# Optimization experiments

Hardware: AMD Instinct MI355X
Metric: run time of the kernel (lower is better)

The kernel has to match this reference:

```python
import math
import jax, jax.numpy as jnp
from jax import lax
import numpy as np

D_MODEL = 2048
BATCH = 4
SEQ = 4096
DEPTH = 2

CTX_LEN = 256
GRID_W = 64
NORM_EPS = 1e-6

HY_WIDTH = D_MODEL
HY_EMB = 33
HY_BANDS = (HY_EMB - 1) // 2
HY_FILTER_HIDDEN = 64
HY_FAST_DECAY_PCT = 0.3
HY_SLOW_DECAY_PCT = 1.5
HY_DECAY_TARGET = 1e-2

RET_HEADS = 8
RET_QK_DIM = D_MODEL // RET_HEADS
RET_V_DIM = 2 * D_MODEL // RET_HEADS
RET_QK_WIDTH = RET_HEADS * RET_QK_DIM
RET_V_WIDTH = RET_HEADS * RET_V_DIM
RET_CHUNK = 128
ROPE_BASE = 10000.0

SPLIT_SIZES = (RET_QK_WIDTH, RET_QK_WIDTH, RET_V_WIDTH, RET_V_WIDTH, 3 * HY_WIDTH, HY_WIDTH, 2 * D_MODEL)
IN_WIDTH = sum(SPLIT_SIZES)
ADA_WIDTH = 3 * D_MODEL


def rmsnorm(x, g):
    xf = x.astype(jnp.float32)
    y = xf * lax.rsqrt(jnp.mean(xf * xf, axis=-1, keepdims=True) + NORM_EPS)
    return (y * g.astype(jnp.float32)).astype(x.dtype)


def ada_modulation(cond, ada_w, ada_b):
    mod = jax.nn.silu(cond) @ ada_w + ada_b
    return jnp.split(mod, 3, axis=-1)


def short_conv(u, w, b):
    L = u.shape[1]
    up = jnp.pad(u, ((0, 0), (1, 1), (0, 0)))
    return up[:, 0:L] * w[0] + up[:, 1:L + 1] * w[1] + up[:, 2:L + 2] * w[2] + b


def hyena_filters(L, w1, b1, w2, b2, w3, b3, freq, w_out):
    t = jnp.linspace(0.0, 1.0, L, dtype=jnp.float32)[:, None]
    ang = 2.0 * math.pi * jnp.arange(L, dtype=jnp.float32)[:, None] / L
    f = jnp.linspace(1e-4, HY_BANDS - 1, HY_BANDS, dtype=jnp.float32)[None, :]
    z = jnp.concatenate([t, jnp.cos(f * ang), -jnp.sin(f * ang)], axis=-1).astype(w1.dtype)
    h = jnp.sin(freq * (z @ w1 + b1))
    h = jnp.sin(freq * (h @ w2 + b2))
    h = jnp.sin(freq * (h @ w3 + b3))
    h = (h @ w_out).astype(jnp.float32)
    max_decay = math.log(HY_DECAY_TARGET) / HY_FAST_DECAY_PCT
    min_decay = math.log(HY_DECAY_TARGET) / HY_SLOW_DECAY_PCT
    deltas = jnp.abs(jnp.linspace(min_decay, max_decay, HY_WIDTH, dtype=jnp.float32))
    window = jnp.exp(-t * deltas[None, :])
    return h[:, :HY_WIDTH] * window, h[:, HY_WIDTH:] * window


def fft_long_conv(u, hf, hb):
    L, C = hf.shape
    k = jnp.concatenate([hf, jnp.zeros((1, C), jnp.float32), hb[1:][::-1]], axis=0)
    kf = jnp.fft.rfft(k, n=2 * L, axis=0)
    uf = jnp.fft.rfft(u.astype(jnp.float32), n=2 * L, axis=1)
    y = jnp.fft.irfft(uf * kf[None], n=2 * L, axis=1)[:, :L]
    return y.astype(u.dtype)


def to_heads(u, d):
    B, L, _ = u.shape
    return u.reshape(B, L, RET_HEADS, d).transpose(0, 2, 1, 3).astype(jnp.float32)


def rotary_2d(u, row, col):
    dh = u.shape[-1]
    half, quarter = dh // 2, dh // 4
    inv = 1.0 / (ROPE_BASE ** (jnp.arange(quarter, dtype=jnp.float32) / quarter))

    def rot(part, pos):
        a = pos[:, None] * inv[None, :]
        cos, sin = jnp.cos(a), jnp.sin(a)
        p1, p2 = part[..., :quarter], part[..., quarter:]
        return jnp.concatenate([p1 * cos - p2 * sin, p1 * sin + p2 * cos], axis=-1)

    return jnp.concatenate([rot(u[..., :half], row), rot(u[..., half:], col)], axis=-1)


def retention_scan(q, k, v, log_gamma, s0):
    B, H, L, _ = q.shape
    dv = v.shape[-1]
    n = L // RET_CHUNK

    def chunks(u):
        return u.reshape(B, H, n, RET_CHUNK, u.shape[-1]).transpose(2, 0, 1, 3, 4)

    idx = jnp.arange(RET_CHUNK, dtype=jnp.float32)
    lg = log_gamma.astype(jnp.float32)[:, None]
    diff = idx[:, None] - idx[None, :]
    inner_decay = jnp.where(diff >= 0, jnp.exp(lg[:, :, None] * jnp.maximum(diff, 0.0)), 0.0)
    q_decay = jnp.exp(lg * (idx + 1.0))[:, :, None]
    k_decay = jnp.exp(lg * (RET_CHUNK - 1.0 - idx))[:, :, None]
    chunk_decay = jnp.exp(lg * RET_CHUNK)[:, :, None]

    def step(s, blk):
        qi, ki, vi = blk
        scores = jnp.einsum('bhqd,bhkd->bhqk', qi, ki) * inner_decay
        o = jnp.einsum('bhqk,bhkv->bhqv', scores, vi) + jnp.einsum('bhqd,bhdv->bhqv', qi * q_decay, s)
        s = s * chunk_decay + jnp.einsum('bhkd,bhkv->bhdv', ki * k_decay, vi)
        return s, o

    s, o = lax.scan(step, s0, (chunks(q), chunks(k), chunks(v)))
    return o.transpose(1, 2, 0, 3, 4).reshape(B, H, L, dv), s


def head_rmsnorm(o):
    return o * lax.rsqrt(jnp.mean(o * o, axis=-1, keepdims=True) + NORM_EPS)


def mixer(h, rope_pos, s0_f, s0_b, w_in, conv_w, conv_b, f_w1, f_b1, f_w2, f_b2, f_w3, f_b3,
          f_freq, f_wout, hy_bias, log_decay, w_hy_out, w_ret_out, w_o):
    B, L, _ = h.shape
    points = np.cumsum(SPLIT_SIZES)[:-1].tolist()
    q, k, v, ret_gate, hy_in, hy_gate, merge_gate = jnp.split(h @ w_in, points, axis=-1)

    hf, hb = hyena_filters(L, f_w1, f_b1, f_w2, f_b2, f_w3, f_b3, f_freq, f_wout)
    hv, hx0, hx1 = jnp.split(short_conv(hy_in, conv_w, conv_b), 3, axis=-1)
    hv = hv * hx1
    hv = fft_long_conv(hv, hf, hb) + hy_bias * hv
    hy_y = hv * hx0

    q = to_heads(q, RET_QK_DIM)
    k = to_heads(k, RET_QK_DIM) * (RET_QK_DIM ** -0.5)
    v = to_heads(v, RET_V_DIM)
    if rope_pos is not None:
        q = rotary_2d(q, rope_pos[0], rope_pos[1])
        k = rotary_2d(k, rope_pos[0], rope_pos[1])
    o_f, s_f = retention_scan(q, k, v, log_decay[0], s0_f)
    o_b, s_b = retention_scan(jnp.flip(q, 2), jnp.flip(k, 2), jnp.flip(v, 2), log_decay[1], s0_b)
    o = head_rmsnorm(o_f + jnp.flip(o_b, 2))
    ret_y = o.transpose(0, 2, 1, 3).reshape(B, L, RET_V_WIDTH).astype(h.dtype)

    g_hy, g_ret = jnp.split(merge_gate, 2, axis=-1)
    hy_out = (hy_y * jax.nn.silu(hy_gate)) @ w_hy_out
    ret_out = (ret_y * jax.nn.silu(ret_gate)) @ w_ret_out
    out = (jax.nn.sigmoid(g_hy) * hy_out + jax.nn.sigmoid(g_ret) * ret_out) @ w_o
    return out, s_f, s_b


def context_states(h_ctx, w_in, log_decay):
    kv = h_ctx @ w_in[:, RET_QK_WIDTH:2 * RET_QK_WIDTH + RET_V_WIDTH]
    k, v = jnp.split(kv, [RET_QK_WIDTH], axis=-1)
    k = to_heads(k, RET_QK_DIM) * (RET_QK_DIM ** -0.5)
    v = to_heads(v, RET_V_DIM)
    L = k.shape[2]
    pos = jnp.arange(L, dtype=jnp.float32)
    w_f = jnp.exp(log_decay[0][:, None] * (L - 1.0 - pos))
    w_b = jnp.exp(log_decay[1][:, None] * pos)
    s_f = jnp.einsum('bhld,hl,bhlv->bhdv', k, w_f, v)
    s_b = jnp.einsum('bhld,hl,bhlv->bhdv', k, w_b, v)
    return s_f, s_b


def setup_inputs(seed: int = 0) -> dict:
    key = jax.random.key(seed)
    ks = jax.random.split(key, 24)
    f32 = jnp.float32

    def nrm(k, shape, s):
        return jax.random.normal(k, shape, f32) * s

    base_decay = np.log(-np.log(1.0 - 2.0 ** (-5.0 - np.arange(RET_HEADS)))).astype(np.float32)
    return {
        "x": nrm(ks[0], (BATCH, SEQ, D_MODEL), 1.0),
        "c": nrm(ks[1], (BATCH, D_MODEL), 1.0),
        "ctx": nrm(ks[2], (BATCH, CTX_LEN, D_MODEL), 1.0),
        "c_ctx": nrm(ks[3], (D_MODEL,), 1.0),
        "ln_g": 1.0 + nrm(ks[4], (DEPTH, D_MODEL), 0.02),
        "ada_w": nrm(ks[5], (DEPTH, D_MODEL, ADA_WIDTH), 0.5 * D_MODEL ** -0.5),
        "ada_b": nrm(ks[6], (DEPTH, ADA_WIDTH), 0.02),
        "w_in": nrm(ks[7], (DEPTH, D_MODEL, IN_WIDTH), D_MODEL ** -0.5),
        "hy_conv_w": nrm(ks[8], (DEPTH, 3, 3 * HY_WIDTH), 3.0 ** -0.5),
        "hy_conv_b": nrm(ks[9], (DEPTH, 3 * HY_WIDTH), 0.02),
        "hy_filt_w1": nrm(ks[10], (DEPTH, HY_EMB, HY_FILTER_HIDDEN), HY_EMB ** -0.5),
        "hy_filt_b1": nrm(ks[11], (DEPTH, HY_FILTER_HIDDEN), 0.02),
        "hy_filt_w2": nrm(ks[12], (DEPTH, HY_FILTER_HIDDEN, HY_FILTER_HIDDEN), HY_FILTER_HIDDEN ** -0.5),
        "hy_filt_b2": nrm(ks[13], (DEPTH, HY_FILTER_HIDDEN), 0.02),
        "hy_filt_w3": nrm(ks[14], (DEPTH, HY_FILTER_HIDDEN, HY_FILTER_HIDDEN), HY_FILTER_HIDDEN ** -0.5),
        "hy_filt_b3": nrm(ks[15], (DEPTH, HY_FILTER_HIDDEN), 0.02),
        "hy_filt_freq": 1.0 + nrm(ks[16], (DEPTH, HY_FILTER_HIDDEN), 0.02),
        "hy_filt_wout": nrm(ks[17], (DEPTH, HY_FILTER_HIDDEN, 2 * HY_WIDTH), 0.2 * HY_FILTER_HIDDEN ** -0.5),
        "hy_bias": nrm(ks[18], (DEPTH, HY_WIDTH), 0.1),
        "ret_decay": jnp.asarray(base_decay)[None, None, :] + nrm(ks[19], (DEPTH, 2, RET_HEADS), 0.01),
        "w_hy_out": nrm(ks[20], (DEPTH, HY_WIDTH, D_MODEL), HY_WIDTH ** -0.5),
        "w_ret_out": nrm(ks[21], (DEPTH, RET_V_WIDTH, D_MODEL), RET_V_WIDTH ** -0.5),
        "w_o": nrm(ks[22], (DEPTH, D_MODEL, D_MODEL), D_MODEL ** -0.5),
        "final_g": 1.0 + nrm(ks[23], (D_MODEL,), 0.02),
    }


def reference(x, c, ctx, c_ctx, ln_g, ada_w, ada_b, w_in, hy_conv_w, hy_conv_b, hy_filt_w1,
              hy_filt_b1, hy_filt_w2, hy_filt_b2, hy_filt_w3, hy_filt_b3, hy_filt_freq,
              hy_filt_wout, hy_bias, ret_decay, w_hy_out, w_ret_out, w_o, final_g):
    B, L, _ = x.shape
    rows = L // GRID_W
    row = jnp.repeat(jnp.arange(rows, dtype=jnp.float32), GRID_W)
    col = jnp.tile(jnp.arange(GRID_W, dtype=jnp.float32), rows)
    zero_state = jnp.zeros((B, RET_HEADS, RET_QK_DIM, RET_V_DIM), jnp.float32)

    for i in range(DEPTH):
        log_decay = -jnp.exp(ret_decay[i].astype(jnp.float32))
        mixer_params = (w_in[i], hy_conv_w[i], hy_conv_b[i], hy_filt_w1[i], hy_filt_b1[i],
                        hy_filt_w2[i], hy_filt_b2[i], hy_filt_w3[i], hy_filt_b3[i],
                        hy_filt_freq[i], hy_filt_wout[i], hy_bias[i], log_decay,
                        w_hy_out[i], w_ret_out[i], w_o[i])

        sh_c, sc_c, g_c = ada_modulation(c_ctx[None, None, :], ada_w[i], ada_b[i])
        h_ctx = rmsnorm(ctx, ln_g[i]) * (1.0 + sc_c) + sh_c
        if i < DEPTH - 1:
            out_c, s_ctx_f, s_ctx_b = mixer(h_ctx, None, zero_state, zero_state, *mixer_params)
            ctx_next = ctx + g_c * out_c
        else:
            s_ctx_f, s_ctx_b = context_states(h_ctx, w_in[i], log_decay)
            ctx_next = ctx

        sh, sc, g = ada_modulation(c[:, None, :], ada_w[i], ada_b[i])
        h = rmsnorm(x, ln_g[i]) * (1.0 + sc) + sh
        out, _, _ = mixer(h, (row, col), s_ctx_f, s_ctx_b, *mixer_params)
        x = x + g * out
        ctx = ctx_next

    return rmsnorm(x, final_g)
```

## Files before the change

### kernel.hip

```cpp
#include <hip/hip_runtime.h>
#include <hip/hip_cooperative_groups.h>
#include <cstdio>
namespace cg = cooperative_groups;
#ifndef PROBE
#define PROBE 0
#endif

typedef unsigned short bf16_t;
typedef short bf16x8 __attribute__((ext_vector_type(8)));
typedef float f32x4 __attribute__((ext_vector_type(4)));
typedef float f32x16 __attribute__((ext_vector_type(16)));
typedef unsigned u32x4 __attribute__((ext_vector_type(4)));
typedef unsigned u32x2 __attribute__((ext_vector_type(2)));
typedef short s16x4 __attribute__((ext_vector_type(4)));
#define DI __device__ __forceinline__

DI int otid(int wid) { int t; asm volatile("v_mbcnt_lo_u32_b32 %0, -1, 0\n\tv_mbcnt_hi_u32_b32 %0, -1, %0" : "=v"(t)); return wid * 64 + t; }
DI float wsum(float v, int lane) {
#pragma unroll
  for (int o = 32; o > 0; o >>= 1) v += __int_as_float(__builtin_amdgcn_ds_bpermute((lane ^ o) << 2, __float_as_int(v)));
  return v; }
DI float bf2f(bf16_t u) { return __uint_as_float(((unsigned)u) << 16); }
typedef __bf16 bf16v2 __attribute__((ext_vector_type(2)));
typedef float f32v2 __attribute__((ext_vector_type(2)));
// ... 245 lines not shown
    const bool rope = (pn < 16) && (u.pm < 64);
    const float4* CS = (const float4*)(ws + OFF_CS) + (wc * 4 + fq) * 2;
#pragma unroll
    for (int ai = 0; ai < 2; ++ai)
#pragma unroll
      for (int m = 0; m < 4; ++m) { const int row = row0 + ai * 128 + m * 16; bf16_t* rowp = base + (size_t)row * ld + col0;
#pragma unroll
        for (int bj = 0; bj < 2; ++bj) { f32x4 v0 = acc[ai][bj][m][0], v1 = acc[ai][bj][m][1];
          if (rope) { const int t = row & 4095, pos = bj ? (t & 63) : (t >> 6); const float4 ca = CS[pos * 32], cb = CS[pos * 32 + 1];
            const f32x4 a = v0, b = v1;
            v0[0] = a[0] * ca.x - b[0] * ca.y; v1[0] = a[0] * ca.y + b[0] * ca.x; v0[1] = a[1] * ca.z - b[1] * ca.w; v1[1] = a[1] * ca.w + b[1] * ca.z;
            v0[2] = a[2] * cb.x - b[2] * cb.y; v1[2] = a[2] * cb.y + b[2] * cb.x; v0[3] = a[3] * cb.z - b[3] * cb.w; v1[3] = a[3] * cb.w + b[3] * cb.z; }
          u32x4 o; o[0] = pk2(v0[0], v0[1]); o[1] = pk2(v0[2], v0[3]); o[2] = pk2(v1[0], v1[1]); o[3] = pk2(v1[2], v1[3]);
          *(u32x4*)(rowp + bj * 128) = o; } }
  }
};
template <int SECOND> struct EpiG23 {
  static constexpr bool PERM = true, AFTER_DRAIN = false;
  unsigned char* ws;
  DI void operator()(const f32x4 (&acc)[2][2][4][2], const pg8::Unit& u, int wr, int wc, int fr, int fq) const {
    bf16_t* T1 = (bf16_t*)(ws + OFF_T1); const bf16_t* MG = (const bf16_t*)(ws + OFF_PMG) + (SECOND ? 2048 : 0);
    const int row0 = u.pm * 256 + wr * 64 + fr, col0 = u.pn * 256 + wc * 32 + 8 * fq;
#pragma unroll
    for (int ai = 0; ai < 2; ++ai)
#pragma unroll
      for (int m = 0; m < 4; ++m) { const size_t row = (size_t)(row0 + ai * 128 + m * 16);
#pragma unroll
        for (int bj = 0; bj < 2; ++bj) { const int col = col0 + bj * 128;
          const u32x4 g = *(const u32x4*)(MG + row * 4096 + col);
          const f32x4 v0 = acc[ai][bj][m][0], v1 = acc[ai][bj][m][1];
          float r[8];
          r[0] = sigmoidf_(lo2f(g[0])) * v0[0]; r[1] = sigmoidf_(hi2f(g[0])) * v0[1]; r[2] = sigmoidf_(lo2f(g[1])) * v0[2]; r[3] = sigmoidf_(hi2f(g[1])) * v0[3];
          r[4] = sigmoidf_(lo2f(g[2])) * v1[0]; r[5] = sigmoidf_(hi2f(g[2])) * v1[1]; r[6] = sigmoidf_(lo2f(g[3])) * v1[2]; r[7] = sigmoidf_(hi2f(g[3])) * v1[3];
          if (SECOND) { const u32x4 t = *(const u32x4*)(T1 + row * 2048 + col);
            r[0] += lo2f(t[0]); r[1] += hi2f(t[0]); r[2] += lo2f(t[1]); r[3] += hi2f(t[1]); r[4] += lo2f(t[2]); r[5] += hi2f(t[2]); r[6] += lo2f(t[3]); r[7] += hi2f(t[3]); }
          u32x4 o; o[0] = pk2(r[0], r[1]); o[1] = pk2(r[2], r[3]); o[2] = pk2(r[4], r[5]); o[3] = pk2(r[6], r[7]);
          *(u32x4*)(T1 + row * 2048 + col) = o; } }
  }
};
struct EpiG4 {
  static constexpr bool PERM = false, AFTER_DRAIN = false;
  const float* xin; const float* cin; float* xout; float* cout; const float* mod;
  DI void operator()(const f32x4 (&acc)[2][2][4][2], const pg8::Unit& u, int wr, int wc, int fr, int fq) const {
    const int row0 = u.pm * 256 + wr * 64 + fr, col0 = u.pn * 256 + wc * 32 + 4 * fq;
#pragma unroll
    for (int ai = 0; ai < 2; ++ai)
#pragma unroll
      for (int m = 0; m < 4; ++m) { const int row = row0 + ai * 128 + m * 16;
        const float* src; float* dst; const float* gate;
        if (row < NLAT) { src = xin + (size_t)row * 2048; dst = xout + (size_t)row * 2048; gate = mod + (row >> 12) * 6144 + 4096; }
        else { src = cin + (size_t)(row - NLAT) * 2048; dst = cout + (size_t)(row - NLAT) * 2048; gate = mod + 4 * 6144 + 4096; }
#pragma unroll
        for (int bj = 0; bj < 2; ++bj)
#pragma unroll
          for (int n = 0; n < 2; ++n) { const int col = col0 + bj * 128 + n * 16;
            const f32x4 xv = *(const f32x4*)(src + col), gv = *(const f32x4*)(gate + col);
            *(f32x4*)(dst + col) = xv + gv * acc[ai][bj][m][n]; } }
  }
};

__device__ void phase_mod(const Params& p, unsigned char* shm) {
  float* sc = (float*)shm; float* red = sc + 5 * 2048;
  const int tid = otid(p.wid);
  for (int i = tid; i < 5 * 2048; i += 512) { const int j = i >> 11, k = i & 2047; const float v = (j < 4) ? p.c[j * 2048 + k] : p.c_ctx[k]; sc[i] = v / (1.f + expf(-v)); }
  __syncthreads();
  { const int i = blockIdx.x * 512 + tid; if (i < 4096) { const int pos = i >> 6, j = i & 63; const float inv = 1.f / powf(10000.f, (float)j / 64.f); float sn, cn; sincosf((float)pos * inv, &sn, &cn); ((float2*)(p.ws + OFF_CS))[i] = make_float2(cn, sn); } }
  float* mod = (float*)(p.ws + OFF_MOD);
  const int cq = tid & 7, ks = tid >> 3;
  for (int it = blockIdx.x; it < 384; it += gridDim.x) {
    const int l = it / 192, nb = (it % 192) * 32;
    const float* W = p.ada_w + (size_t)l * 2048 * 6144 + nb + cq * 4;
    float acc[5][4];
#pragma unroll
    for (int j = 0; j < 5; ++j) { acc[j][0] = 0.f; acc[j][1] = 0.f; acc[j][2] = 0.f; acc[j][3] = 0.f; }
#pragma unroll 4
    for (int kk = 0; kk < 32; ++kk) { const int k = ks * 32 + kk; const float4 w = *(const float4*)(W + (size_t)k * 6144);
#pragma unroll
      for (int j = 0; j < 5; ++j) { const float s = sc[j * 2048 + k]; acc[j][0] += s * w.x; acc[j][1] += s * w.y; acc[j][2] += s * w.z; acc[j][3] += s * w.w; } }
#pragma unroll
    for (int j = 0; j < 5; ++j)
#pragma unroll
      for (int e = 0; e < 4; ++e) red[ks * 160 + j * 32 + cq * 4 + e] = acc[j][e];
    __syncthreads();
    if (tid < 160) { float s = 0.f; for (int q = 0; q < 64; ++q) s += red[q * 160 + tid]; const int j = tid >> 5, n = nb + (tid & 31); mod[(l * 5 + j) * 6144 + n] = s + p.ada_b[l * 6144 + n]; }
    __syncthreads();
  }
}

__device__ void cvt_group(int wid, const float* W, bf16_t* Wt, int K, int N, int k0, int n0, float scale, float* tile, bool perm) {
  const int tid = otid(wid);
  float4 v[8];
  int nsrc = n0 + (tid & 15) * 4;
  if (perm) { const int pc = (n0 & 255) + (tid & 15) * 4, r = pc & 127; nsrc = (n0 & ~255) + (pc & 128) + (r >> 3) * 4 + 64 * ((r >> 2) & 1); }
#pragma unroll
  for (int q = 0; q < 4; ++q)
#pragma unroll
    for (int rr = 0; rr < 2; ++rr) { const int k = (tid >> 4) + 32 * rr; v[q * 2 + rr] = *(const float4*)(W + (size_t)(k0 + q * 64 + k) * N + nsrc); }
#pragma unroll
  for (int q = 0; q < 4; ++q)
#pragma unroll
    for (int rr = 0; rr < 2; ++rr) { const int k = (tid >> 4) + 32 * rr, n = (tid & 15) * 4; float* t = tile + q * 4160 + k * 65 + n; const float4 x = v[q * 2 + rr]; t[0] = x.x; t[1] = x.y; t[2] = x.z; t[3] = x.w; }
  __syncthreads();
#pragma unroll
  for (int q = 0; q < 4; ++q) { const int n = tid >> 3, k8 = (tid & 7) * 8; const float* t = tile + q * 4160; u32x4 o;
#pragma unroll
    for (int e = 0; e < 4; ++e) o[e] = pk2(t[(k8 + 2 * e) * 65 + n] * scale, t[(k8 + 2 * e + 1) * 65 + n] * scale);
    *(u32x4*)(Wt + (size_t)(n0 + n) * K + k0 + q * 64 + k8) = o; }
  __syncthreads();
}
__device__ void phase_cvt(const Params& p, int l, unsigned char* shm) {
  float* tile = (float*)shm;
  for (int it = blockIdx.x; it < 4096; it += gridDim.x) {
    if (it < 3072) { const int kg = it & 7, n0 = (it >> 3) * 64;
      cvt_group(p.wid, p.w_in + (size_t)l * DM * INW, (bf16_t*)(p.ws + OFF_WTIN), DM, INW, kg * 256, n0, (n0 >= 2048 && n0 < 4096) ? 0.0625f : 1.f, tile, n0 < 4096); }
    else if (it < 3328) { const int e = it - 3072; cvt_group(p.wid, p.w_hy_out + (size_t)l * DM * DM, (bf16_t*)(p.ws + OFF_WTHY), DM, DM, (e & 7) * 256, (e >> 3) * 64, 1.f, tile, false); }
    else if (it < 3840) { const int e = it - 3328; cvt_group(p.wid, p.w_ret_out + (size_t)l * 4096 * DM, (bf16_t*)(p.ws + OFF_WTRET), 4096, DM, (e & 15) * 256, (e >> 4) * 64, 1.f, tile, false); }
    else { const int e = it - 3840; cvt_group(p.wid, p.w_o + (size_t)l * DM * DM, (bf16_t*)(p.ws + OFF_WTO), DM, DM, (e & 7) * 256, (e >> 3) * 64, 1.f, tile, false); }
  }
}

DI void filt_item(const Params& p, int l, int Ls, int T, bool isctx, unsigned char* shm) {
  float* z = (float*)shm; float* ha = z + 17 * 36; float* hb = ha + 17 * 64;
  const int tid = otid(p.wid);
  const float* w1 = p.fw1 + l * 33 * 64; const float* b1 = p.fb1 + l * 64; const float* w2 = p.fw2 + l * 4096; const float* b2 = p.fb2 + l * 64;
  const float* w3 = p.fw3 + l * 4096; const float* b3 = p.fb3 + l * 64; const float* fq = p.ffreq + l * 64; const float* wout = p.fwout + (size_t)l * 64 * 4096;
  float* w1s = z + 2816; float* w2s = w1s + 2112; float* w3s = w2s + 4096;
  { const float4 a0 = ((const float4*)w2)[tid], a1 = ((const float4*)w2)[tid + 512], b0 = ((const float4*)w3)[tid], b1 = ((const float4*)w3)[tid + 512];
    const float4 c0 = ((const float4*)w1)[tid]; float4 c1 = c0; if (tid < 16) c1 = ((const float4*)w1)[tid + 512];
    ((float4*)w2s)[tid] = a0; ((float4*)w2s)[tid + 512] = a1; ((float4*)w3s)[tid] = b0; ((float4*)w3s)[tid + 512] = b1; ((float4*)w1s)[tid] = c0; if (tid < 16) ((float4*)w1s)[tid + 512] = c1; }
  for (int i = tid; i < 17 * 33; i += 512) { const int pl = i / 33, f = i % 33; int pp = T * 16 + pl; if (pp > Ls - 1) pp = Ls - 1;
    float val;
    if (f == 0) val = (float)pp / (float)(Ls - 1);
    else { const int j = (f - 1) & 15; const float fj = 1e-4f + (float)j * ((15.f - 1e-4f) / 15.f); const float ang = 6.283185307179586f * (float)pp / (float)Ls; const float a = fj * ang; val = (f <= 16) ? cosf(a) : -sinf(a); }
    z[pl * 36 + f] = val; }
  __syncthreads();
  for (int idx = tid; idx < 17 * 16; idx += 512) { const int pl = idx >> 4, j0 = (idx & 15) * 4; float a[4] = {0.f, 0.f, 0.f, 0.f};
#pragma unroll 3
    for (int k = 0; k < 33; ++k) { const float v = z[pl * 36 + k]; const float4 w = *(const float4*)(w1s + k * 64 + j0); a[0] += v * w.x; a[1] += v * w.y; a[2] += v * w.z; a[3] += v * w.w; }
#pragma unroll
    for (int e = 0; e < 4; ++e) ha[pl * 64 + j0 + e] = sinf(fq[j0 + e] * (a[e] + b1[j0 + e])); }
  __syncthreads();
  for (int idx = tid; idx < 17 * 16; idx += 512) { const int pl = idx >> 4, j0 = (idx & 15) * 4; float a[4] = {0.f, 0.f, 0.f, 0.f};
#pragma unroll 4
    for (int k = 0; k < 64; ++k) { const float v = ha[pl * 64 + k]; const float4 w = *(const float4*)(w2s + k * 64 + j0); a[0] += v * w.x; a[1] += v * w.y; a[2] += v * w.z; a[3] += v * w.w; }
#pragma unroll
    for (int e = 0; e < 4; ++e) hb[pl * 64 + j0 + e] = sinf(fq[j0 + e] * (a[e] + b2[j0 + e])); }
  __syncthreads();
  for (int idx = tid; idx < 17 * 16; idx += 512) { const int pl = idx >> 4, j0 = (idx & 15) * 4; float a[4] = {0.f, 0.f, 0.f, 0.f};
#pragma unroll 4
    for (int k = 0; k < 64; ++k) { const float v = hb[pl * 64 + k]; const float4 w = *(const float4*)(w3s + k * 64 + j0); a[0] += v * w.x; a[1] += v * w.y; a[2] += v * w.z; a[3] += v * w.w; }
#pragma unroll
    for (int e = 0; e < 4; ++e) ha[pl * 64 + j0 + e] = sinf(fq[j0 + e] * (a[e] + b3[j0 + e])); }
  __syncthreads();
  const int c2 = tid * 8; const bool isb = c2 >= 2048; const int cb = c2 & 2047;
  const float mind = logf(0.01f) / 1.5f, maxd = logf(0.01f) / 0.3f;
  bf16_t* G = (bf16_t*)(p.ws + OFF_G + (size_t)l * G_LAYER); float* GC = (float*)(p.ws + OFF_GC);
  for (int pgh = 0; pgh < 4; ++pgh) {
    const int pg = pgh >> 1, c4 = c2 + (pgh & 1) * 4;
    const int plb = pg * 8 + (isb ? 0 : 1);
    float acc[8][4];
#pragma unroll
    for (int e = 0; e < 8; ++e) { acc[e][0] = 0.f; acc[e][1] = 0.f; acc[e][2] = 0.f; acc[e][3] = 0.f; }
#pragma unroll 8
    for (int k = 0; k < 64; ++k) { const float4 wa = *(const float4*)(wout + k * 4096 + c4);
#pragma unroll
      for (int e = 0; e < 8; ++e) { const float h = ha[(plb + e) * 64 + k]; acc[e][0] += h * wa.x; acc[e][1] += h * wa.y; acc[e][2] += h * wa.z; acc[e][3] += h * wa.w; } }
    const int pp0 = T * 16 + plb;
#pragma unroll
    for (int cc = 0; cc < 4; ++cc) { const int c = (c4 & 2047) + cc; const float delta = fabsf(mind + (float)c * ((maxd - mind) / 2047.f));
      float v[8];
#pragma unroll
      for (int e = 0; e < 8; ++e) { const int pp = pp0 + e; v[e] = (pp < Ls) ? acc[e][cc] * __expf(-((float)pp / (float)(Ls - 1)) * delta) : 0.f; }
      if (!isctx) {
        bf16_t* Gc = G + (size_t)c * GLEN;
        if (isb) {
          if (pp0 == 0) { for (int e = 1; e < 8; ++e) Gc[LOFF + e] = f2bf(v[e]); }
          else { u32x4 o; o[0] = pk2(v[0], v[1]); o[1] = pk2(v[2], v[3]); o[2] = pk2(v[4], v[5]); o[3] = pk2(v[6], v[7]); *(u32x4*)(Gc + LOFF + pp0) = o; }
        } else {
          u32x4 o; o[0] = pk2(v[7], v[6]); o[1] = pk2(v[5], v[4]); o[2] = pk2(v[3], v[2]); o[3] = pk2(v[1], v[0]); *(u32x4*)(Gc + LOFF - pp0 - 7) = o;
        }
      } else {
        float* Gc = GC + (size_t)c * 512;
#pragma unroll
        for (int e = 0; e < 8; ++e) { const int pp = pp0 + e; if (isb) { if (pp >= 1 && pp < Ls) Gc[256 - pp] = v[e]; } else { if (pp < Ls) Gc[256 + pp] = v[e]; } }
      }
    }
  }
  if (T == 0 && !isb) {
#pragma unroll 1
    for (int cc = 0; cc < 8; ++cc) { float a = 0.f;
#pragma unroll 4
      for (int k = 0; k < 64; ++k) a += ha[k] * wout[k * 4096 + c2 + cc];
      if (!isctx) G[(size_t)(cb + cc) * GLEN + LOFF] = f2bf(a); else GC[(size_t)(cb + cc) * 512 + 256] = a; }
  }
  __syncthreads();
}
__device__ void phase_filters(const Params& p, unsigned char* shm) {
  for (int it = blockIdx.x; it < 528; it += gridDim.x) { const bool ic = it >= 512; filt_item(p, ic ? 0 : (it >> 8), ic ? CTXL : SEQ, ic ? it - 512 : (it & 255), ic, shm); }
}

__device__ void phase_norm(const Params& p, int l) {
  const int lane = otid(p.wid) & 63, gw = blockIdx.x * 8 + (otid(p.wid) >> 6), nw = gridDim.x * 8;
  const float* mod = (const float*)(p.ws + OFF_MOD) + (size_t)l * 5 * 6144; const float* lng = p.ln_g + l * 2048;
  bf16_t* H = (bf16_t*)(p.ws + OFF_H);
  for (int r = gw; r < MT; r += nw) {
    const float* src; int j;
    if (r < NLAT) { src = (l == 0 ? p.x : p.out) + (size_t)r * 2048; j = r >> 12; }
    else { src = (l == 0 ? p.ctx : (const float*)(p.ws + OFF_CTXR)) + (size_t)(r - NLAT) * 2048; j = 4; }
    const float* sh = mod + j * 6144; const float* sc = sh + 2048;
    float4 v[8]; float ss = 0.f;
#pragma unroll
    for (int i = 0; i < 8; ++i) { v[i] = *(const float4*)(src + i * 256 + lane * 4); ss += v[i].x * v[i].x + v[i].y * v[i].y + v[i].z * v[i].z + v[i].w * v[i].w; }
    ss = wsum(ss, lane);
    const float rs = rsqrtf(ss * (1.f / 2048.f) + 1e-6f);
#pragma unroll
    for (int i = 0; i < 8; ++i) { const int col = i * 256 + lane * 4; const float4 g = *(const float4*)(lng + col), a = *(const float4*)(sc + col), b = *(const float4*)(sh + col);
      u32x2 o; o[0] = pk2(v[i].x * rs * g.x * (1.f + a.x) + b.x, v[i].y * rs * g.y * (1.f + a.y) + b.y); o[1] = pk2(v[i].z * rs * g.z * (1.f + a.z) + b.z, v[i].w * rs * g.w * (1.f + a.w) + b.w);
      *(u32x2*)(H + (size_t)r * 2048 + col) = o; }
  }
}
__device__ void phase_final(const Params& p) {
  const int lane = otid(p.wid) & 63, gw = blockIdx.x * 8 + (otid(p.wid) >> 6), nw = gridDim.x * 8;
  for (int r = gw; r < NLAT; r += nw) {
    float* src = p.out + (size_t)r * 2048; float4 v[8]; float ss = 0.f;
#pragma unroll
    for (int i = 0; i < 8; ++i) { v[i] = *(const float4*)(src + i * 256 + lane * 4); ss += v[i].x * v[i].x + v[i].y * v[i].y + v[i].z * v[i].z + v[i].w * v[i].w; }
    ss = wsum(ss, lane);
    const float rs = rsqrtf(ss * (1.f / 2048.f) + 1e-6f);
#pragma unroll
    for (int i = 0; i < 8; ++i) { const int col = i * 256 + lane * 4; const float4 g = *(const float4*)(p.final_g + col); float4 o; o.x = v[i].x * rs * g.x; o.y = v[i].y * rs * g.y; o.z = v[i].z * rs * g.z; o.w = v[i].w * rs * g.w; *(float4*)(src + col) = o; }
  }
}

DI void tok_tile(int tk, int& b, int& t0, bool& isctx) { if (tk < 256) { b = tk >> 6; t0 = (tk & 63) * 64; isctx = false; } else { b = (tk - 256) >> 2; t0 = ((tk - 256) & 3) * 64; isctx = true; } }
DI int tok_row(int b, int t, bool isctx) { return isctx ? NLAT + b * CTXL + t : b * SEQ + t; }

__device__ void phase_prep(const Params& p, int l, unsigned char* shm, int mask) {
  const int tid = otid(p.wid), lane = tid & 63;
  unsigned char* reg2 = shm + 32768;
  (void)lane;
  if (mask & 4) { float* in = (float*)reg2;
    bf16_t* ut = (bf16_t*)(reg2 + 3 * 66 * 64 * 4);
    const bf16_t* PHY = (const bf16_t*)(p.ws + OFF_PHY); bf16_t* HV = (bf16_t*)(p.ws + OFF_HV); bf16_t* HX0 = (bf16_t*)(p.ws + OFF_HX0);
    const float* cw = p.conv_w + (size_t)l * 3 * 6144; const float* cb = p.conv_b + (size_t)l * 6144;
    const int nit = ((l == 0) ? 272 : 256) * 32;
    u32x4 pre[4];
#define PC_DECODE(it_) const int tk = (it_) >> 5, c0 = ((it_) & 31) * 64; int b, t0; bool isctx; tok_tile(tk, b, t0, isctx); const int Ls = isctx ? CTXL : SEQ; const int row0 = tok_row(b, t0, isctx);
#define PC_LOAD(it_) do { PC_DECODE(it_) _Pragma("unroll") for (int e = 0; e < 4; ++e) { const int id = tid + 512 * e; const int pi = id / 528, rem = id % 528, rr = rem >> 3, pc = rem & 7; const int t = t0 - 1 + rr; \
        u32x4 v; v[0] = 0u; v[1] = 0u; v[2] = 0u; v[3] = 0u; if (id < 1584 && t >= 0 && t < Ls) v = *(const u32x4*)(PHY + (size_t)(row0 - 1 + rr) * 6144 + pi * 2048 + c0 + pc * 8); pre[e] = v; } } while (0)
    if ((int)blockIdx.x < nit) PC_LOAD((int)blockIdx.x);
    for (int it = blockIdx.x; it < nit; it += gridDim.x) {
      PC_DECODE(it) (void)Ls;
#pragma unroll
      for (int e = 0; e < 4; ++e) { const int id = tid + 512 * e; if (id < 1584) { const int pi = id / 528, rem = id % 528, rr = rem >> 3, pc = rem & 7; const u32x4 v = pre[e];
        float* d = in + (pi * 66 + rr) * 64 + pc * 8;
        *(float4*)d = make_float4(lo2f(v[0]), hi2f(v[0]), lo2f(v[1]), hi2f(v[1])); *(float4*)(d + 4) = make_float4(lo2f(v[2]), hi2f(v[2]), lo2f(v[3]), hi2f(v[3])); } }
      if (it + (int)gridDim.x < nit) PC_LOAD(it + (int)gridDim.x);
      __syncthreads();
      { const int cg8 = (tid & 7) * 8, tok = tid >> 3;
        float cv[3][8];
#pragma unroll
        for (int pi = 0; pi < 3; ++pi) { const float* wp = cw + pi * 2048 + c0 + cg8;
          const float4 ba = *(const float4*)(cb + pi * 2048 + c0 + cg8), bb = *(const float4*)(cb + pi * 2048 + c0 + cg8 + 4);
          cv[pi][0] = ba.x; cv[pi][1] = ba.y; cv[pi][2] = ba.z; cv[pi][3] = ba.w; cv[pi][4] = bb.x; cv[pi][5] = bb.y; cv[pi][6] = bb.z; cv[pi][7] = bb.w;
#pragma unroll
          for (int k = 0; k < 3; ++k) { const float4 wa = *(const float4*)(wp + k * 6144), wb = *(const float4*)(wp + k * 6144 + 4);
            const float* ip = in + (pi * 66 + tok + k) * 64 + cg8; const float4 xa = *(const float4*)ip, xb = *(const float4*)(ip + 4);
            cv[pi][0] += xa.x * wa.x; cv[pi][1] += xa.y * wa.y; cv[pi][2] += xa.z * wa.z; cv[pi][3] += xa.w * wa.w; cv[pi][4] += xb.x * wb.x; cv[pi][5] += xb.y * wb.y; cv[pi][6] += xb.z * wb.z; cv[pi][7] += xb.w * wb.w; } }
        u32x4 hvp, hxp;
#pragma unroll
        for (int e = 0; e < 4; ++e) { hvp[e] = pk2(cv[0][2 * e] * cv[2][2 * e], cv[0][2 * e + 1] * cv[2][2 * e + 1]); hxp[e] = pk2(cv[1][2 * e], cv[1][2 * e + 1]); }
        *(u32x4*)(HV + (size_t)(row0 + tok) * 2048 + c0 + cg8) = hvp; *(u32x4*)(HX0 + (size_t)(row0 + tok) * 2048 + c0 + cg8) = hxp;
#pragma unroll
        for (int e = 0; e < 4; ++e) { ut[(cg8 + 2 * e) * 66 + tok] = (bf16_t)(hvp[e] & 0xffffu); ut[(cg8 + 2 * e + 1) * 66 + tok] = (bf16_t)(hvp[e] >> 16); } }
      __syncthreads();
      { const int c = tid >> 3, pc = tid & 7; u32x4 o;
#pragma unroll
        for (int e = 0; e < 4; ++e) o[e] = (unsigned)ut[c * 66 + pc * 8 + 2 * e] | ((unsigned)ut[c * 66 + pc * 8 + 2 * e + 1] << 16);
        bf16_t* dst = isctx ? (bf16_t*)(p.ws + OFF_UTC) + ((size_t)(c0 + c) * NB + b) * CTXL + t0 + pc * 8 : (bf16_t*)(p.ws + OFF_UT) + ((size_t)(c0 + c) * NB + b) * SEQ + t0 + pc * 8;
        *(u32x4*)dst = o; }
    }
    __syncthreads();
#undef PC_DECODE
#undef PC_LOAD
  }
}

__device__ void phase_post(const Params& p, int l, unsigned char* shm, int mask) {
  const int tid = otid(p.wid), lane = tid & 63;
  const bf16_t* HV = (const bf16_t*)(p.ws + OFF_HV); const bf16_t* HX0 = (const bf16_t*)(p.ws + OFF_HX0); const bf16_t* PHG = (const bf16_t*)(p.ws + OFF_PHG);
  bf16_t* AH = (bf16_t*)(p.ws + OFF_H); const float* hbias = p.hy_bias + l * 2048;
  if (mask & 1) { float* yt = (float*)shm;
    const bf16_t* UT = (const bf16_t*)(p.ws + OFF_UT);
    const int nit = 256 * 32; u32x4 pre;
#define PA_LOAD(it_) do { const int tk_ = (it_) >> 5, c0_ = ((it_) & 31) * 64, b_ = tk_ >> 6, t0_ = (tk_ & 63) * 64; pre = *(const u32x4*)(UT + ((size_t)(c0_ + (tid >> 3)) * NB + b_) * SEQ + t0_ + (tid & 7) * 8); } while (0)
    if ((int)blockIdx.x < nit) PA_LOAD((int)blockIdx.x);
    for (int it = blockIdx.x; it < nit; it += gridDim.x) {
      const int tk = it >> 5, c0 = (it & 31) * 64, b = tk >> 6, t0 = (tk & 63) * 64, row0 = b * SEQ + t0;
      { const int c = tid >> 3, pc = tid & 7; const u32x4 v = pre; float* d = yt + (pc * 8) * 65 + c;
        d[0] = lo2f(v[0]); d[65] = hi2f(v[0]); d[130] = lo2f(v[1]); d[195] = hi2f(v[1]); d[260] = lo2f(v[2]); d[325] = hi2f(v[2]); d[390] = lo2f(v[3]); d[455] = hi2f(v[3]); }
      if (it + (int)gridDim.x < nit) PA_LOAD(it + (int)gridDim.x);
      __syncthreads();
      { const int cg8 = (tid & 7) * 8, tok = tid >> 3; const size_t o = (size_t)(row0 + tok) * 2048 + c0 + cg8;
        const u32x4 hv = *(const u32x4*)(HV + o), hx = *(const u32x4*)(HX0 + o), hg = *(const u32x4*)(PHG + o);
        const float4 ba = *(const float4*)(hbias + c0 + cg8), bb = *(const float4*)(hbias + c0 + cg8 + 4);
        const float hb[8] = {ba.x, ba.y, ba.z, ba.w, bb.x, bb.y, bb.z, bb.w}; const float* yp = yt + tok * 65 + cg8; u32x4 r;
#pragma unroll
        for (int e = 0; e < 4; ++e) { const float a0 = (yp[2 * e] + hb[2 * e] * lo2f(hv[e])) * lo2f(hx[e]) * siluf_(lo2f(hg[e])), a1 = (yp[2 * e + 1] + hb[2 * e + 1] * hi2f(hv[e])) * hi2f(hx[e]) * siluf_(hi2f(hg[e])); r[e] = pk2(a0, a1); }
        *(u32x4*)(AH + o) = r; }
      __syncthreads();
    }
#undef PA_LOAD
  }
  if (l == 0 && (mask & 2)) { float* gc = (float*)shm; float* us = gc + 32 * 512;
    const bf16_t* UTC = (const bf16_t*)(p.ws + OFF_UTC); const float* GC = (const float*)(p.ws + OFF_GC);
    for (int it = blockIdx.x; it < 16 * 64; it += gridDim.x) {
      const int tk = it >> 6, c0 = (it & 63) * 32, b = tk >> 2, t0 = (tk & 3) * 64, row0 = NLAT + b * CTXL + t0;
#pragma unroll 8
      for (int i = tid; i < 32 * 512; i += 512) gc[i] = GC[(size_t)(c0 + (i >> 9)) * 512 + (i & 511)];
#pragma unroll 8
      for (int i = tid; i < 32 * 256; i += 512) us[i] = bf2f(UTC[((size_t)(c0 + (i >> 8)) * NB + b) * CTXL + (i & 255)]);
      __syncthreads();
      { const int t = tid & 63, cg4 = tid >> 6;
#pragma unroll 1
        for (int e = 0; e < 4; ++e) { const int c = cg4 * 4 + e; const float* g = gc + c * 512 + 256 + t0 + t; const float* u = us + c * 256; float a = 0.f;
#pragma unroll 8
          for (int s = 0; s < 256; ++s) a += u[s] * g[-s];
          const size_t o = (size_t)(row0 + t) * 2048 + c0 + c; const float hv = bf2f(HV[o]);
          AH[o] = f2bf((a + hbias[c0 + c] * hv) * bf2f(HX0[o]) * siluf_(bf2f(PHG[o]))); } }
      __syncthreads();
    }
  }
  if (mask & 4) { bf16_t* OF = (bf16_t*)(p.ws + OFF_OF); const bf16_t* OB = (const bf16_t*)(p.ws + OFF_OB); const bf16_t* RG = (const bf16_t*)(p.ws + OFF_PRG);
    const int gw = blockIdx.x * 8 + (tid >> 6), nw = gridDim.x * 8; const int nrows = (l == 0) ? MT : NLAT;
#pragma unroll 2
    for (int it = gw; it < nrows * 8; it += nw) { const size_t o = (size_t)(it >> 3) * 4096 + (it & 7) * 512 + lane * 8;
      const u32x4 a = *(const u32x4*)(OF + o), bq = *(const u32x4*)(OB + o), g = *(const u32x4*)(RG + o);
      float v[8]; float ss = 0.f;
#pragma unroll
      for (int e = 0; e < 4; ++e) { v[2 * e] = lo2f(a[e]) + lo2f(bq[e]); v[2 * e + 1] = hi2f(a[e]) + hi2f(bq[e]); ss += v[2 * e] * v[2 * e] + v[2 * e + 1] * v[2 * e + 1]; }
      ss = wsum(ss, lane);
      const float rs = rsqrtf(ss * (1.f / 512.f) + 1e-6f);
      u32x4 r;
#pragma unroll
      for (int e = 0; e < 4; ++e) r[e] = pk2(v[2 * e] * rs * siluf_(lo2f(g[e])), v[2 * e + 1] * rs * siluf_(hi2f(g[e])));
      *(u32x4*)(OF + o) = r; }
  }
}

__device__ void phase_conv(const Params& p, int l, unsigned char* shm) {
  const int tid = otid(p.wid), lane = tid & 63, wid = tid >> 6;
  bf16_t* Gs = (bf16_t*)shm;
  bf16_t* Us = (bf16_t*)(shm + 2 * GLEN * 2);
  { unsigned zz = 0u; asm volatile("" : "+v"(zz)); u32x4 z; z[0] = zz; z[1] = zz; z[2] = zz; z[3] = zz; for (int i = tid; i < 2 * 4 * USTR / 8; i += 512) ((u32x4*)Us)[i] = z; }
  __syncthreads();
  const int ch = wid >> 2, q = wid & 3, i = lane & 31, g = lane >> 5, a_l = i >> 2, b = i & 3;
  const bf16_t* G = (const bf16_t*)(p.ws + OFF_G + (size_t)l * G_LAYER); bf16_t* UT = (bf16_t*)(p.ws + OFF_UT);
  const int mb = LOFF - i + 8 * g - 128 * (8 * q + 7);
  const unsigned sh = (unsigned)(mb & 1) * 16u;
  const unsigned* Gd = (const unsigned*)(Gs + ch * GLEN) + (mb >> 1);
  const bf16_t* Ub = Us + (ch * 4 + b) * USTR + 136 * (a_l + 1) + 8 * g;
#define CONV_LDFRAG(dst, n) do { const unsigned* q_ = Gd + 8 * (n); const unsigned d0 = q_[0], d1 = q_[1], d2 = q_[2], d3 = q_[3], d4 = q_[4]; u32x4 r_; \
    r_[0] = __builtin_amdgcn_alignbit(d1, d0, sh); r_[1] = __builtin_amdgcn_alignbit(d2, d1, sh); r_[2] = __builtin_amdgcn_alignbit(d3, d2, sh); r_[3] = __builtin_amdgcn_alignbit(d4, d3, sh); \
    dst = __builtin_bit_cast(bf16x8, r_); } while (0)
  for (int pr = blockIdx.x; pr < 1024; pr += gridDim.x) {
    for (int id = tid; id < 2 * (GLEN / 2); id += 512) { const int cc = id / (GLEN / 2), dw = id % (GLEN / 2);
      unsigned v = ((const unsigned*)(G + (size_t)(pr * 2 + cc) * GLEN))[dw]; const int m = dw * 2;
      if (m < 33 || m > 8223) v &= 0xffff0000u; if (m + 1 < 33 || m + 1 > 8223) v &= 0x0000ffffu;
      ((unsigned*)Gs)[cc * (GLEN / 2) + dw] = v; }
    for (int id = tid; id < 2 * 4 * 512; id += 512) { const int cc = id >> 11, bb = (id >> 9) & 3, s8 = id & 511;
      const u32x4 v = *(const u32x4*)(UT + ((size_t)(pr * 2 + cc) * 4 + bb) * SEQ + s8 * 8); const int sp = 1024 + s8 * 8;
      *(u32x4*)(Us + (cc * 4 + bb) * USTR + sp + 8 * (sp >> 7)) = v; }
    __syncthreads();
    bf16x8 W[8]; f32x16 acc[4];
#pragma unroll
    for (int h = 0; h < 4; ++h)
#pragma unroll
      for (int e = 0; e < 16; ++e) acc[h][e] = 0.f;
    CONV_LDFRAG(W[2], -6); CONV_LDFRAG(W[3], -5); CONV_LDFRAG(W[4], -4); CONV_LDFRAG(W[5], -3); CONV_LDFRAG(W[6], -2); CONV_LDFRAG(W[7], -1);
#pragma unroll 1
    for (int it = 0; it < 39; ++it) {
#pragma unroll
      for (int u = 0; u < 8; ++u) {
        CONV_LDFRAG(W[u], it * 8 + u);
        const bf16x8 bf = *(const bf16x8*)(Ub + 136 * it + 16 * u);
#pragma unroll
        for (int h = 0; h < 4; ++h) acc[h] = __builtin_amdgcn_mfma_f32_32x32x16_bf16(W[(u - 2 * h) & 7], bf, acc[h], 0, 0, 0);
      }
    }
    { bf16_t* yrow = UT + ((size_t)(pr * 2 + ch) * 4 + b) * SEQ + 128 * (8 * q + a_l) + 4 * g;
#pragma unroll
      for (int h = 0; h < 4; ++h)
#pragma unroll
        for (int rq = 0; rq < 4; ++rq) { u32x2 o; o[0] = pk2(acc[h][4 * rq], acc[h][4 * rq + 1]); o[1] = pk2(acc[h][4 * rq + 2], acc[h][4 * rq + 3]); *(u32x2*)(yrow + 32 * h + 8 * rq) = o; } }
    __syncthreads();
  }
#undef CONV_LDFRAG
}

template <int KD> DI f32x16 mma_tile(f32x16 acc, const bf16_t* A, int lda, const bf16_t* B, int ldb, int lane) {
  const int r = lane & 31, g8 = (lane >> 5) * 8; const bf16_t* ap = A + r * lda + g8; const bf16_t* bp = B + r * ldb + g8;
#pragma unroll 4
  for (int k0 = 0; k0 < KD; k0 += 16) acc = __builtin_amdgcn_mfma_f32_32x32x16_bf16(*(const bf16x8*)(ap + k0), *(const bf16x8*)(bp + k0), acc, 0, 0, 0);
  return acc;
}
DI bf16x8 tr_frag(const bf16_t* img, int ld, int lane) {
  const int h = lane >> 5, blk = (lane >> 4) & 1, q = (lane & 15) >> 2, pp = lane & 3;
  const bf16_t* a = img + (8 * h + q) * ld + 16 * blk + 4 * pp;
  const s16x4 r0 = __builtin_amdgcn_ds_read_tr16_b64_v4i16((__attribute__((address_space(3))) s16x4*)a);
  const s16x4 r1 = __builtin_amdgcn_ds_read_tr16_b64_v4i16((__attribute__((address_space(3))) s16x4*)(a + 4 * ld));
  bf16x8 f; f[0] = r0[0]; f[1] = r0[1]; f[2] = r0[2]; f[3] = r0[3]; f[4] = r1[0]; f[5] = r1[1]; f[6] = r1[2]; f[7] = r1[3]; return f;
}
__device__ void phase_ret(const Params& p, int l, unsigned char* shm) {
  constexpr int QS = 264, VS = 144, TS = 72;
  const int tid = otid(p.wid), lane = tid & 63, wid = tid >> 6, g = lane >> 5;
  bf16_t* Qs = (bf16_t*)shm; bf16_t* Ks = Qs + 64 * QS; bf16_t* Vs = Ks + 64 * QS; bf16_t* Ps = Vs + 64 * VS; bf16_t* Sts = Ps + 64 * TS;
  const bf16_t* PQ = (const bf16_t*)(p.ws + OFF_PQ); const bf16_t* PK = (const bf16_t*)(p.ws + OFF_PK); const bf16_t* PV = (const bf16_t*)(p.ws + OFF_PV);
  for (int it0 = blockIdx.x; it0 < 256; it0 += gridDim.x) {
    int it = it0;
    if (gridDim.x == 256) { const int xcd = it0 & 7, idx = it0 >> 3; it = ((xcd + 8 * (idx >> 2)) << 2) | (idx & 3); }
    const int sl = it & 3, dir = (it >> 2) & 1, h = (it >> 3) & 7, b = it >> 6;
    const float lg = -expf(p.ret_decay[(l * 2 + dir) * 8 + h]);
    bf16_t* O = (bf16_t*)(p.ws + (dir ? OFF_OB : OFF_OF));
    for (int i = tid; i < 128 * QS / 2; i += 512) ((unsigned*)Sts)[i] = 0u;
    f32x16 S[4], cross;
#pragma unroll
    for (int x = 0; x < 4; ++x)
#pragma unroll
      for (int e = 0; e < 16; ++e) S[x][e] = 0.f;
#pragma unroll
    for (int e = 0; e < 16; ++e) cross[e] = 0.f;
    const float cd = __expf(lg * 64.f);
    const int tid2 = otid(p.wid), ln2 = tid2 & 63, g2 = ln2 >> 5, w2 = tid2 >> 6;
    float mk[16], dkv[2];
#pragma unroll
    for (int e = 0; e < 2; ++e) { const int tok = (tid2 >> 4) + 32 * e; dkv[e] = __expf(lg * (float)(dir ? tok : 63 - tok)); }
    const int wq = w2 & 3, s_tj = wq >> 1, s_ti = wq & 1;
    const int o_tc = w2 >> 1, o_ti = w2 & 1;
    { const int i = s_ti * 32 + (ln2 & 31);
#pragma unroll
      for (int e = 0; e < 16; ++e) { const int j = s_tj * 32 + (e & 3) + 8 * (e >> 2) + 4 * g2; const int diff = dir ? (j - i) : (i - j); mk[e] = diff >= 0 ? __expf(lg * (float)(dir ? -i : i - 63)) : 0.f; } }
    const int qi = o_ti * 32 + (ln2 & 31);
    const float qd = __expf(lg * (float)(dir ? 64 - qi : qi + 1));
    u32x4 rq[4], rk[4], rv[2];
    const unsigned qo_l = (unsigned)(tid >> 5) * 2048u + (unsigned)(h * 256 + (tid & 31) * 8);
    const unsigned vo_l = (unsigned)(tid >> 4) * 4096u + (unsigned)(h * 512 + sl * 128 + (tid & 15) * 8);
#define RET_CHUNK(step_, isctx_, t0_) do { if ((step_) < 4) { isctx_ = true; t0_ = (dir ? 3 - (step_) : (step_)) * 64; } else { isctx_ = false; const int cn_ = (step_) - 4; t0_ = (dir ? 63 - cn_ : cn_) * 64; } } while (0)
#define RET_LOAD(step_) do { bool ic_; int t0n_; RET_CHUNK(step_, ic_, t0n_); const unsigned rw_ = (unsigned)tok_row(b, t0n_, ic_); \
      _Pragma("unroll") for (int e = 0; e < 4; ++e) { rq[e] = *(const u32x4*)(PQ + (rw_ * 2048u + qo_l + (unsigned)e * 32768u)); rk[e] = *(const u32x4*)(PK + (rw_ * 2048u + qo_l + (unsigned)e * 32768u)); } \
      _Pragma("unroll") for (int e = 0; e < 2; ++e) rv[e] = *(const u32x4*)(PV + (rw_ * 4096u + vo_l + (unsigned)e * 131072u)); } while (0)
    RET_LOAD(0);
#pragma unroll 1
    for (int step = 0; step < 68; ++step) {
      bool isctx; int t0; RET_CHUNK(step, isctx, t0);
      const int row0 = tok_row(b, t0, isctx);
      __syncthreads();
#pragma unroll
      for (int e = 0; e < 4; ++e) { const int row = (tid >> 5) + 16 * e, pc = tid & 31; *(u32x4*)(Qs + row * QS + pc * 8) = rq[e]; *(u32x4*)(Ks + row * QS + pc * 8) = rk[e]; }
#pragma unroll
      for (int e = 0; e < 2; ++e) { u32x4 o;
#pragma unroll
        for (int w = 0; w < 4; ++w) o[w] = pk2(lo2f(rv[e][w]) * dkv[e], hi2f(rv[e][w]) * dkv[e]);
        *(u32x4*)(Vs + ((tid >> 4) + 32 * e) * VS + (tid & 15) * 8) = o; }
      if (step + 1 < 68) RET_LOAD(step + 1);
      __syncthreads();
      if (wid < 4) {
        f32x16 sc;
#pragma unroll
        for (int e = 0; e < 16; ++e) sc[e] = 0.f;
        sc = mma_tile<256>(sc, Ks + s_tj * 32 * QS, QS, Qs + s_ti * 32 * QS, QS, lane);
        const int i = s_ti * 32 + (lane & 31);
#pragma unroll
        for (int r4 = 0; r4 < 4; ++r4) { u32x2 o; o[0] = pk2(sc[4 * r4] * mk[4 * r4], sc[4 * r4 + 1] * mk[4 * r4 + 1]); o[1] = pk2(sc[4 * r4 + 2] * mk[4 * r4 + 2], sc[4 * r4 + 3] * mk[4 * r4 + 3]);
          *(u32x2*)(Ps + i * TS + s_tj * 32 + 8 * r4 + 4 * g) = o; }
      }
#pragma unroll
      for (int e = 0; e < 16; ++e) cross[e] = 0.f;
      cross = mma_tile<256>(cross, Sts + o_tc * 32 * QS, QS, Qs + o_ti * 32 * QS, QS, lane);
      __syncthreads();
      { f32x16 in_;
#pragma unroll
        for (int e = 0; e < 16; ++e) in_[e] = 0.f;
        const bf16_t* pb = Ps + (o_ti * 32 + (lane & 31)) * TS + 8 * g;
#pragma unroll
        for (int ks = 0; ks < 4; ++ks) in_ = __builtin_amdgcn_mfma_f32_32x32x16_bf16(tr_frag(Vs + 16 * ks * VS + 32 * o_tc, VS, lane), *(const bf16x8*)(pb + 16 * ks), in_, 0, 0, 0);
        const unsigned ob = (unsigned)(row0 + qi) * 4096u + (unsigned)(h * 512 + sl * 128 + o_tc * 32 + 4 * g);
#pragma unroll
        for (int r4 = 0; r4 < 4; ++r4) { u32x2 o; o[0] = pk2(in_[4 * r4] + qd * cross[4 * r4], in_[4 * r4 + 1] + qd * cross[4 * r4 + 1]); o[1] = pk2(in_[4 * r4 + 2] + qd * cross[4 * r4 + 2], in_[4 * r4 + 3] + qd * cross[4 * r4 + 3]);
          *(u32x2*)(O + (ob + (unsigned)(8 * r4))) = o; } }
      { bf16x8 ka[4];
#pragma unroll
        for (int ks = 0; ks < 4; ++ks) ka[ks] = tr_frag(Ks + 16 * ks * QS + 32 * wid, QS, lane);
#pragma unroll
        for (int x = 0; x < 4; ++x) {
#pragma unroll
          for (int e = 0; e < 16; ++e) S[x][e] *= cd;
#pragma unroll
          for (int ks = 0; ks < 4; ++ks) S[x] = __builtin_amdgcn_mfma_f32_32x32x16_bf16(ka[ks], tr_frag(Vs + 16 * ks * VS + 32 * x, VS, lane), S[x], 0, 0, 0);
          const int c = x * 32 + (lane & 31);
#pragma unroll
          for (int r4 = 0; r4 < 4; ++r4) { u32x2 o; o[0] = pk2(S[x][4 * r4], S[x][4 * r4 + 1]); o[1] = pk2(S[x][4 * r4 + 2], S[x][4 * r4 + 3]); *(u32x2*)(Sts + c * QS + wid * 32 + 8 * r4 + 4 * g) = o; } } }
    }
    __syncthreads();
  }
#undef RET_CHUNK
#undef RET_LOAD
}

__global__ void __launch_bounds__(512, 2) mega(Params p_in) {
  Params p = p_in; p.wid = __builtin_amdgcn_readfirstlane((int)(threadIdx.x >> 6));
  extern __shared__ __attribute__((aligned(16))) unsigned char shm[];
  cg::grid_group grid = cg::this_grid();
  PG8_LAS unsigned char* lds = (PG8_LAS unsigned char*)shm;
  volatile XLAS unsigned* xst = (volatile XLAS unsigned*)(lds + 163824);
  if (otid(p.wid) == 0) { xst[0] = 0u; xst[1] = 0u; }
  __syncthreads();
  const XcdBarrier xb = xcd_barrier_post((unsigned*)(p.ws + OFF_BAR), xst, otid(p.wid) == 0);
  const bf16_t* H = (const bf16_t*)(p.ws + OFF_H);
#pragma unroll 1
  for (int rep = 0; rep < (PROBE == 1 ? 2 : 1); ++rep) { phase_filters(p, shm); phase_mod(p, shm); }
  grid.sync();
  for (int l = 0; l < 2; ++l) {
// ... 58 lines not shown
```

Before: 7.307 ms.

## Transpose Hyena filter buffer to tap-major layout and double-buffer filter weight loads

```diff
diff --git a/kernel.hip b/kernel.hip
--- a/kernel.hip
+++ b/kernel.hip
@@ -421,46 +421,50 @@
 #pragma unroll
     for (int e = 0; e < 4; ++e) ha[pl * 64 + j0 + e] = sinf(fq[j0 + e] * (a[e] + b3[j0 + e])); }
   __syncthreads();
-  const int c2 = tid * 8; const bool isb = c2 >= 2048; const int cb = c2 & 2047;
+  const int cb = tid * 4;
   const float mind = logf(0.01f) / 1.5f, maxd = logf(0.01f) / 0.3f;
   bf16_t* G = (bf16_t*)(p.ws + OFF_G + (size_t)l * G_LAYER); float* GC = (float*)(p.ws + OFF_GC);
+  float delta[4];
+#pragma unroll
+  for (int cc = 0; cc < 4; ++cc) delta[cc] = fabsf(mind + (float)(cb + cc) * ((maxd - mind) / 2047.f));
+#pragma unroll 1
   for (int pgh = 0; pgh < 4; ++pgh) {
-    const int pg = pgh >> 1, c4 = c2 + (pgh & 1) * 4;
-    const int plb = pg * 8 + (isb ? 0 : 1);
+    const int pg = pgh >> 1; const bool isb = (pgh & 1) != 0; const int c4 = cb + (isb ? 2048 : 0);
+    const int plb = pg * 8;
     float acc[8][4];
 #pragma unroll
     for (int e = 0; e < 8; ++e) { acc[e][0] = 0.f; acc[e][1] = 0.f; acc[e][2] = 0.f; acc[e][3] = 0.f; }
-#pragma unroll 8
-    for (int k = 0; k < 64; ++k) { const float4 wa = *(const float4*)(wout + k * 4096 + c4);
-#pragma unroll
-      for (int e = 0; e < 8; ++e) { const float h = ha[(plb + e) * 64 + k]; acc[e][0] += h * wa.x; acc[e][1] += h * wa.y; acc[e][2] += h * wa.z; acc[e][3] += h * wa.w; } }
+    float4 wA[8], wB[8];
+#define FILT_LOAD(buf, kb_) do { _Pragma("unroll") for (int j = 0; j < 8; ++j) buf[j] = *(const float4*)(wout + ((kb_) * 8 + j) * 4096 + c4); } while (0)
+#define FILT_FMA(buf, kb_) do { _Pragma("unroll") for (int j = 0; j < 8; ++j) { const float4 wa = buf[j]; const int k = (kb_) * 8 + j; \
+      _Pragma("unroll") for (int e = 0; e < 8; ++e) { const float h = ha[(plb + e) * 64 + k]; acc[e][0] += h * wa.x; acc[e][1] += h * wa.y; acc[e][2] += h * wa.z; acc[e][3] += h * wa.w; } } } while (0)
+    FILT_LOAD(wA, 0);
+#pragma unroll 1
+    for (int kb = 0; kb < 8; kb += 2) {
+      FILT_LOAD(wB, kb + 1);
+      asm volatile("" ::: "memory");
+      FILT_FMA(wA, kb);
+      asm volatile("" ::: "memory");
+      if (kb + 2 < 8) FILT_LOAD(wA, kb + 2);
+      asm volatile("" ::: "memory");
+      FILT_FMA(wB, kb + 1);
+      asm volatile("" ::: "memory");
+    }
+#undef FILT_LOAD
+#undef FILT_FMA
     const int pp0 = T * 16 + plb;
 #pragma unroll
-    for (int cc = 0; cc < 4; ++cc) { const int c = (c4 & 2047) + cc; const float delta = fabsf(mind + (float)c * ((maxd - mind) / 2047.f));
-      float v[8];
-#pragma unroll
-      for (int e = 0; e < 8; ++e) { const int pp = pp0 + e; v[e] = (pp < Ls) ? acc[e][cc] * __expf(-((float)pp / (float)(Ls - 1)) * delta) : 0.f; }
-      if (!isctx) {
-        bf16_t* Gc = G + (size_t)c * GLEN;
-        if (isb) {
-          if (pp0 == 0) { for (int e = 1; e < 8; ++e) Gc[LOFF + e] = f2bf(v[e]); }
-          else { u32x4 o; o[0] = pk2(v[0], v[1]); o[1] = pk2(v[2], v[3]); o[2] = pk2(v[4], v[5]); o[3] = pk2(v[6], v[7]); *(u32x4*)(Gc + LOFF + pp0) = o; }
-        } else {
-          u32x4 o; o[0] = pk2(v[7], v[6]); o[1] = pk2(v[5], v[4]); o[2] = pk2(v[3], v[2]); o[3] = pk2(v[1], v[0]); *(u32x4*)(Gc + LOFF - pp0 - 7) = o;
-        }
-      } else {
-        float* Gc = GC + (size_t)c * 512;
-#pragma unroll
-        for (int e = 0; e < 8; ++e) { const int pp = pp0 + e; if (isb) { if (pp >= 1 && pp < Ls) Gc[256 - pp] = v[e]; } else { if (pp < Ls) Gc[256 + pp] = v[e]; } }
+    for (int e = 0; e < 8; ++e) { const int pp = pp0 + e; const float tt = (float)pp / (float)(Ls - 1);
+      if (pp < Ls && !(isb && pp == 0)) {
+        float v[4];
+#pragma unroll
+        for (int cc = 0; cc < 4; ++cc) v[cc] = acc[e][cc] * __expf(-tt * delta[cc]);
+        if (!isctx) { const int m = isb ? LOFF + pp : LOFF - pp; u32x2 o; o[0] = pk2(v[0], v[1]); o[1] = pk2(v[2], v[3]); *(u32x2*)(G + (size_t)m * 2048 + cb) = o; }
+        else { const int idx = isb ? 256 - pp : 256 + pp;
+#pragma unroll
+          for (int cc = 0; cc < 4; ++cc) GC[(size_t)(cb + cc) * 512 + idx] = v[cc]; }
       }
     }
-  }
-  if (T == 0 && !isb) {
-#pragma unroll 1
-    for (int cc = 0; cc < 8; ++cc) { float a = 0.f;
-#pragma unroll 4
-      for (int k = 0; k < 64; ++k) a += ha[k] * wout[k * 4096 + c2 + cc];
-      if (!isctx) G[(size_t)(cb + cc) * GLEN + LOFF] = f2bf(a); else GC[(size_t)(cb + cc) * 512 + 256] = a; }
   }
   __syncthreads();
 }
@@ -633,10 +637,9 @@
     r_[0] = __builtin_amdgcn_alignbit(d1, d0, sh); r_[1] = __builtin_amdgcn_alignbit(d2, d1, sh); r_[2] = __builtin_amdgcn_alignbit(d3, d2, sh); r_[3] = __builtin_amdgcn_alignbit(d4, d3, sh); \
     dst = __builtin_bit_cast(bf16x8, r_); } while (0)
   for (int pr = blockIdx.x; pr < 1024; pr += gridDim.x) {
-    for (int id = tid; id < 2 * (GLEN / 2); id += 512) { const int cc = id / (GLEN / 2), dw = id % (GLEN / 2);
-      unsigned v = ((const unsigned*)(G + (size_t)(pr * 2 + cc) * GLEN))[dw]; const int m = dw * 2;
-      if (m < 33 || m > 8223) v &= 0xffff0000u; if (m + 1 < 33 || m + 1 > 8223) v &= 0x0000ffffu;
-      ((unsigned*)Gs)[cc * (GLEN / 2) + dw] = v; }
+#pragma unroll 4
+    for (int m = tid; m < GLEN; m += 512) { unsigned v = *(const unsigned*)(G + (size_t)m * 2048 + 2 * pr); if (m < 33 || m > 8223) v = 0u;
+      Gs[m] = (bf16_t)(v & 0xffffu); Gs[GLEN + m] = (bf16_t)(v >> 16); }
     for (int id = tid; id < 2 * 4 * 512; id += 512) { const int cc = id >> 11, bb = (id >> 9) & 3, s8 = id & 511;
       const u32x4 v = *(const u32x4*)(UT + ((size_t)(pr * 2 + cc) * 4 + bb) * SEQ + s8 * 8); const int sp = 1024 + s8 * 8;
       *(u32x4*)(Us + (cc * 4 + bb) * USTR + sp + 8 * (sp >> 7)) = v; }
```

New measurement: 7.181 ms. No clear change (-1.7%).
